# Kernel optimization log

Hardware: AMD Instinct MI355X
Metric: run time of the kernel (lower is better)

The kernel has to match this reference:

```python
"""One inference step (DEPTH layers) of a hybrid decoder trunk: Griffin-style parallel gated merge of
a causal multi-scale pooling mixer (PoolFormer) and a multi-scale retention mixer (RetNet), each
widened with a SiLU gate path, wrapped in sandwich RMSNorm and adaLN shift/scale/gate conditioning.

Inputs:
  x_prompt  (BATCH, SEQ, D_MODEL)           new sequences, positions 0..SEQ-1
  x_sample  (DEC_BATCH, DEC_SEQ, D_MODEL)   new tokens at positions PAST_LEN..PAST_LEN+DEC_SEQ-1
  state_pool (DEPTH, DEC_BATCH, POOL_BUF, D_POOL)       last 15 pooling-branch input rows
  state_ret  (DEPTH, DEC_BATCH, N_HEADS, HEAD_DK, HEAD_DV) retention recurrent state
  c_prompt (BATCH, D_MODEL), c_sample (DEC_BATCH, D_MODEL)  conditioning vectors
  weights (leading DEPTH axis)
Returns tuple:
  (y_prompt (BATCH, SEQ, D_MODEL),
   y_sample (DEC_BATCH, DEC_SEQ, D_MODEL),
   new_state_pool_prompt (DEPTH, BATCH, POOL_BUF, D_POOL),
   new_state_ret_prompt  (DEPTH, BATCH, N_HEADS, HEAD_DK, HEAD_DV),
   new_state_pool_sample (DEPTH, DEC_BATCH, POOL_BUF, D_POOL),
   new_state_ret_sample  (DEPTH, DEC_BATCH, N_HEADS, HEAD_DK, HEAD_DV))
"""
import jax, jax.numpy as jnp
from jax import lax

D_MODEL = 2048
BATCH = 4
SEQ = 2048
DEPTH = 1
DEC_BATCH = 128
DEC_SEQ = 1
PAST_LEN = 16384

D_POOL = D_MODEL // 2
POOL_WINDOWS = (2, 4, 8, 16)
POOL_GROUPS = len(POOL_WINDOWS)
POOL_GROUP_DIM = D_POOL // POOL_GROUPS
POOL_BUF = max(POOL_WINDOWS) - 1
N_HEADS = 8
HEAD_DK = D_MODEL // 16
HEAD_DV = D_MODEL // 8
D_QK = N_HEADS * HEAD_DK
D_V = N_HEADS * HEAD_DV
CHUNK = 128
ROPE_BASE = 10000.0
EPS = 1e-6
D_IN = 2 * D_POOL + 2 * D_QK + 2 * D_V
SPLITS = (D_POOL, 2 * D_POOL, 2 * D_POOL + D_QK, 2 * D_POOL + 2 * D_QK, 2 * D_POOL + 2 * D_QK + D_V)


def rmsnorm(x, g):
    xf = x.astype(jnp.float32)
    xf = xf * lax.rsqrt(jnp.mean(xf * xf, axis=-1, keepdims=True) + EPS)
    return xf * g.astype(jnp.float32)


def rotary(x, start):
    T = x.shape[1]
    half = HEAD_DK // 2
    inv = ROPE_BASE ** (-jnp.arange(half, dtype=jnp.float32) / half)
    pos = start + jnp.arange(T, dtype=jnp.float32)
    ang = pos[:, None] * inv[None, :]
    cos = jnp.cos(ang)[None, :, None, :]
    sin = jnp.sin(ang)[None, :, None, :]
    x1, x2 = x[..., :half], x[..., half:]
    return jnp.concatenate([x1 * cos - x2 * sin, x1 * sin + x2 * cos], axis=-1)


def pool_mixer(xa, buf, start, pool_w, pool_scale):
    B, T, _ = xa.shape
    P = POOL_BUF
    ext = jnp.concatenate([buf.astype(jnp.float32), xa.astype(jnp.float32)], axis=1)
    cs = jnp.concatenate([jnp.zeros((B, 1, D_POOL), jnp.float32), jnp.cumsum(ext, axis=1)], axis=1)
    pos = start + jnp.arange(T)
    outs = []
    for g, w in enumerate(POOL_WINDOWS):
        sl = slice(g * POOL_GROUP_DIM, (g + 1) * POOL_GROUP_DIM)
        win = cs[:, P + 1:P + 1 + T, sl] - cs[:, P + 1 - w:P + 1 - w + T, sl]
        cnt = jnp.minimum(pos + 1, w).astype(jnp.float32)[None, :, None]
        outs.append(win / cnt - ext[:, P:, sl])
    pooled = jnp.stack(outs, axis=2)
    mixed = jnp.einsum('btgc,gcd->btgd', pooled, pool_w).reshape(B, T, D_POOL) * pool_scale
    return mixed, ext[:, -POOL_BUF:]


def retention(q, k, v, S0):
    B, H, T, _ = q.shape
    C = min(CHUNK, T)
    NC = T // C
    lg = jnp.log1p(-jnp.power(2.0, -5.0 - jnp.arange(N_HEADS, dtype=jnp.float32)))
    idx = jnp.arange(C, dtype=jnp.float32)
    diff = idx[:, None] - idx[None, :]
    dmask = jnp.where(diff[None] >= 0, jnp.exp(jnp.maximum(diff, 0.0)[None] * lg[:, None, None]), 0.0)
    q_dec = jnp.exp((idx + 1.0)[None, :] * lg[:, None])[..., None]
    k_dec = jnp.exp((C - 1.0 - idx)[None, :] * lg[:, None])[..., None]
    chunk_dec = jnp.exp(C * lg)[:, None, None]

    def to_chunks(a):
        return jnp.moveaxis(a.reshape(B, H, NC, C, a.shape[-1]), 2, 0)

    def step(S, inp):
        qc, kc, vc = inp
        scores = jnp.einsum('bhld,bhmd->bhlm', qc, kc) * dmask
        o = jnp.einsum('bhlm,bhmv->bhlv', scores, vc) + jnp.einsum('bhld,bhdv->bhlv', qc * q_dec, S)
        S = chunk_dec * S + jnp.einsum('bhld,bhlv->bhdv', kc * k_dec, vc)
        return S, o

    S, o = lax.scan(step, S0, (to_chunks(q), to_chunks(k), to_chunks(v)))
    o = jnp.moveaxis(o, 0, 2).reshape(B, H, T, HEAD_DV)
    return o, S


def mixer_layer(x, c, buf, S0, start, ada_w, ada_b, g_pre, g_post, w_in, pool_w, pool_scale,
                gn_g, w_a_proj, w_b_proj, w_merge, b_merge, w_out):
    B, T, _ = x.shape
    mod = jax.nn.silu(c.astype(jnp.float32)) @ ada_w + ada_b
    shift, scale, gate = jnp.split(mod, 3, axis=-1)
    h = rmsnorm(x, g_pre) * (1.0 + scale[:, None]) + shift[:, None]
    z = h @ w_in
    a_x, a_g, q, k, v, b_g = jnp.split(z, SPLITS, axis=-1)
    y_a, new_buf = pool_mixer(a_x, buf, start, pool_w, pool_scale)
    y_a = y_a * jax.nn.silu(a_g)
    q = rotary(q.reshape(B, T, N_HEADS, HEAD_DK), start)
    k = rotary(k.reshape(B, T, N_HEADS, HEAD_DK), start) * (HEAD_DK ** -0.5)
    v = v.reshape(B, T, N_HEADS, HEAD_DV)
    o, S = retention(q.transpose(0, 2, 1, 3), k.transpose(0, 2, 1, 3), v.transpose(0, 2, 1, 3),
                     S0.astype(jnp.float32))
    o = o.transpose(0, 2, 1, 3)
    mu = jnp.mean(o, axis=-1, keepdims=True)
    var = jnp.mean(jnp.square(o - mu), axis=-1, keepdims=True)
    o = (o - mu) * lax.rsqrt(var + EPS) * gn_g
    y_b = o.reshape(B, T, D_V) * jax.nn.silu(b_g)
    ya = y_a @ w_a_proj
    yb = y_b @ w_b_proj
    gates = jax.nn.sigmoid(h @ w_merge + b_merge)
    g_a, g_b = jnp.split(gates, 2, axis=-1)
    out = rmsnorm((g_a * ya + g_b * yb) @ w_out, g_post)
    y = x.astype(jnp.float32) + gate[:, None] * out
    return y.astype(x.dtype), new_buf.astype(buf.dtype), S.astype(S0.dtype)


def setup_inputs(seed: int = 0) -> dict:
    key = jax.random.key(seed)
    ks = jax.random.split(key, 20)
    f32 = jnp.float32
    nrm = lambda k, shape, s: jax.random.normal(k, shape, f32) * s
    D = D_MODEL
    return {
        'x_prompt': nrm(ks[0], (BATCH, SEQ, D), 1.0),
        'x_sample': nrm(ks[1], (DEC_BATCH, DEC_SEQ, D), 1.0),
        'state_pool': nrm(ks[2], (DEPTH, DEC_BATCH, POOL_BUF, D_POOL), 1.0),
        'state_ret': nrm(ks[3], (DEPTH, DEC_BATCH, N_HEADS, HEAD_DK, HEAD_DV), 0.5),
        'c_prompt': nrm(ks[4], (BATCH, D), 1.0),
        'c_sample': nrm(ks[5], (DEC_BATCH, D), 1.0),
        'ada_w': nrm(ks[6], (DEPTH, D, 3 * D), 0.5 * D ** -0.5),
        'ada_b': nrm(ks[7], (DEPTH, 3 * D), 0.02),
        'g_pre': 1.0 + nrm(ks[8], (DEPTH, D), 0.02),
        'g_post': 1.0 + nrm(ks[9], (DEPTH, D), 0.02),
        'w_in': nrm(ks[10], (DEPTH, D, D_IN), D ** -0.5),
        'pool_w': nrm(ks[11], (DEPTH, POOL_GROUPS, POOL_GROUP_DIM, POOL_GROUP_DIM), POOL_GROUP_DIM ** -0.5),
        'pool_scale': 1.0 + nrm(ks[12], (DEPTH, D_POOL), 0.02),
        'gn_g': 1.0 + nrm(ks[13], (DEPTH, N_HEADS, HEAD_DV), 0.02),
        'w_a_proj': nrm(ks[14], (DEPTH, D_POOL, D), D_POOL ** -0.5),
        'w_b_proj': nrm(ks[15], (DEPTH, D_V, D), D_V ** -0.5),
        'w_merge': nrm(ks[16], (DEPTH, D, 2 * D), D ** -0.5),
        'b_merge': nrm(ks[17], (DEPTH, 2 * D), 0.02),
        'w_out': nrm(ks[18], (DEPTH, D, D), D ** -0.5),
    }


def reference(x_prompt, x_sample, state_pool, state_ret, c_prompt, c_sample, ada_w, ada_b, g_pre, g_post,
              w_in, pool_w, pool_scale, gn_g, w_a_proj, w_b_proj, w_merge, b_merge, w_out):
    xp, xs = x_prompt, x_sample
    pool_p, ret_p, pool_s, ret_s = [], [], [], []
    for l in range(DEPTH):
        params = (ada_w[l], ada_b[l], g_pre[l], g_post[l], w_in[l], pool_w[l], pool_scale[l], gn_g[l],
                  w_a_proj[l], w_b_proj[l], w_merge[l], b_merge[l], w_out[l])
        buf0 = jnp.zeros((xp.shape[0], POOL_BUF, D_POOL), state_pool.dtype)
        S00 = jnp.zeros((xp.shape[0], N_HEADS, HEAD_DK, HEAD_DV), state_ret.dtype)
        xp, bp, sp = mixer_layer(xp, c_prompt, buf0, S00, 0, *params)
        xs, bs, ss = mixer_layer(xs, c_sample, state_pool[l], state_ret[l], PAST_LEN, *params)
        pool_p.append(bp)
        ret_p.append(sp)
        pool_s.append(bs)
        ret_s.append(ss)
    new_pool_prompt = jnp.stack(pool_p, axis=0)
    new_ret_prompt = jnp.stack(ret_p, axis=0)
    new_pool_sample = jnp.stack(pool_s, axis=0)
    new_ret_sample = jnp.stack(ret_s, axis=0)
    return (xp, xs, new_pool_prompt, new_ret_prompt, new_pool_sample, new_ret_sample)
```

## Files before the change

kernel.hip:

```cpp
#include <hip/hip_runtime.h>
#include <cstdio>
#include <cstdint>

#ifndef PH_MASK
#define PH_MASK 511
#endif
#ifndef REP_PHASE
#define REP_PHASE -1
#define REP_N 1
#endif
#ifndef MK_N_LAUNCHES
#define MK_N_LAUNCHES 1
#endif

namespace pg8 {
#define PG8_LAS __attribute__((address_space(3)))
typedef unsigned short bf16_t;
typedef short bf16x8 __attribute__((ext_vector_type(8)));
typedef float f32x4 __attribute__((ext_vector_type(4)));
typedef unsigned u32x4 __attribute__((ext_vector_type(4)));
typedef unsigned u32x2 __attribute__((ext_vector_type(2)));
constexpr int BM = 256, BK = 64, HALF = 128, HTB = HALF * BK * 2  , STAGE_BYTES = 8 * HTB, NXCD = 8, WGM = 8;

__host__ __device__ __forceinline__ int lds_byte(int r, int c) { const int st = (r >> 4) * 2 + (c >> 5), rr = r & 15, cc = c & 31, ob = rr * 64 + cc * 2; return st * 1024 + (ob ^ (((ob >> 9) & 1) << 5)); }
// ... 361 lines not shown
            }
            return;
        }
        const int act = (cs >= ZC_GA) ? 2 : (((cs >= ZC_AG && cs < ZC_Q) || (cs >= ZC_BG)) ? 1 : 0);
        const int col = cs + 8 * fq;
        f32x4 bv[2];
#pragma unroll
        for (int n = 0; n < 2; ++n) bv[n] = (act == 2) ? *(const f32x4*)(bmerge + (col - ZC_GA) + 4 * n) : (f32x4){0.f, 0.f, 0.f, 0.f};
#pragma unroll
        for (int m = 0; m < NM; ++m) {
            const int row = row0 + m * 16;
            f32x4 v0 = a[m][0] + bv[0], v1 = a[m][1] + bv[1];
            if (act == 1) {
#pragma unroll
                for (int e = 0; e < 4; ++e) { v0[e] = silu_(v0[e]); v1[e] = silu_(v1[e]); }
            } else if (act == 2) {
#pragma unroll
                for (int e = 0; e < 4; ++e) { v0[e] = sigmoidf_(v0[e]); v1[e] = sigmoidf_(v1[e]); }
            }
            u32x4 w; w.x = cvt_pk_bf16(v0[0], v0[1]); w.y = cvt_pk_bf16(v0[2], v0[3]); w.z = cvt_pk_bf16(v1[0], v1[1]); w.w = cvt_pk_bf16(v1[2], v1[3]);
            bf16* dst = (cs < ZC_AG) ? AX + (size_t)row * DPOOL + col : (cs < ZC_Q) ? AG + (size_t)row * DPOOL + (col - ZC_AG) : (cs < ZC_BG) ? Vb + (size_t)hm_row(row, (cs - ZC_V) >> 8) * DV + (col & 255)
                      : (cs < ZC_GA) ? BG + (size_t)hm_row(row, (cs - ZC_BG) >> 8) * DV + (col & 255) : (cs < ZC_GB) ? GA + (size_t)row * DM + (col - ZC_GA) : GB + (size_t)row * DM + (col - ZC_GB);
            *(u32x4*)dst = w;
            if (cs < ZC_AG) {
                if (row < MP) { const int t = row & (SEQ - 1); if (t >= SEQ - 15) { float* o = out_pp + ((size_t)((row >> 11) * 15 + (t - (SEQ - 15)))) * DPOOL + col; *(f32x4*)o = v0; *(f32x4*)(o + 4) = v1; } }
                else if (row < MP + MS) { float* o = out_ps + ((size_t)((row - MP) * 15 + 14)) * DPOOL + col; *(f32x4*)o = v0; *(f32x4*)(o + 4) = v1; }
            }
        }
    }
    template <int NM> __device__ __forceinline__ void mid(pg8::f32x4 (&)[NM][2], int, int, int) const {}
};
struct EpiPool {
    static constexpr bool PERM = true; static constexpr int MID_T = 0;
    bf16* Y; const bf16* AG; const float* pscale;
    template <int NM> __device__ __forceinline__ void core(const pg8::f32x4 (&a)[NM][2], int row0, int cs, int fq) const {
        using namespace pg8;
        const int col = cs + 8 * fq;
        const f32x4 ps0 = *(const f32x4*)(pscale + col), ps1 = *(const f32x4*)(pscale + col + 4);
#pragma unroll
        for (int m = 0; m < NM; ++m) {
            const int row = row0 + m * 16;
            const u32x4 g = *(const u32x4*)(AG + (size_t)row * DPOOL + col);
            f32x4 v0 = a[m][0] * ps0, v1 = a[m][1] * ps1;
            v0[0] *= bf_lo(g.x); v0[1] *= bf_hi(g.x); v0[2] *= bf_lo(g.y); v0[3] *= bf_hi(g.y);
            v1[0] *= bf_lo(g.z); v1[1] *= bf_hi(g.z); v1[2] *= bf_lo(g.w); v1[3] *= bf_hi(g.w);
            u32x4 w; w.x = cvt_pk_bf16(v0[0], v0[1]); w.y = cvt_pk_bf16(v0[2], v0[3]); w.z = cvt_pk_bf16(v1[0], v1[1]); w.w = cvt_pk_bf16(v1[2], v1[3]);
            *(u32x4*)(Y + (size_t)row * LDY + col) = w;
        }
    }
    template <int NM> __device__ __forceinline__ void mid(pg8::f32x4 (&)[NM][2], int, int, int) const {}
};
struct EpiMerge {
    static constexpr bool PERM = true; static constexpr int MID_T = 16;
    bf16* O; const bf16* GA; const bf16* GB;
    template <int NM> __device__ __forceinline__ void mid(pg8::f32x4 (&a)[NM][2], int row0, int cs, int fq) const {
        using namespace pg8;
        const size_t zoff = (size_t)row0 * DM + cs + 8 * fq; const bf16* za = GA + zoff; const bf16* zb = GB + zoff;
        asm volatile("" : "+v"(za), "+v"(zb));
#pragma unroll
        for (int m = 0; m < NM; ++m) {
            const u32x4 ga = *(const u32x4*)(za + (size_t)(m * 16) * DM), gb = *(const u32x4*)(zb + (size_t)(m * 16) * DM);
            f32x4& v0 = a[m][0]; f32x4& v1 = a[m][1];
            v0[0] *= bf_lo(ga.x) * __builtin_amdgcn_rcpf(bf_lo(gb.x)); v0[1] *= bf_hi(ga.x) * __builtin_amdgcn_rcpf(bf_hi(gb.x)); v0[2] *= bf_lo(ga.y) * __builtin_amdgcn_rcpf(bf_lo(gb.y)); v0[3] *= bf_hi(ga.y) * __builtin_amdgcn_rcpf(bf_hi(gb.y));
            v1[0] *= bf_lo(ga.z) * __builtin_amdgcn_rcpf(bf_lo(gb.z)); v1[1] *= bf_hi(ga.z) * __builtin_amdgcn_rcpf(bf_hi(gb.z)); v1[2] *= bf_lo(ga.w) * __builtin_amdgcn_rcpf(bf_lo(gb.w)); v1[3] *= bf_hi(ga.w) * __builtin_amdgcn_rcpf(bf_hi(gb.w));
            if (m & 1) asm volatile("" ::: "memory");
        }
    }
    template <int NM> __device__ __forceinline__ void core(const pg8::f32x4 (&a)[NM][2], int row0, int cs, int fq) const {
        using namespace pg8;
        const int col = cs + 8 * fq;
#pragma unroll
        for (int m = 0; m < NM; ++m) {
            const int row = row0 + m * 16;
            const u32x4 g = *(const u32x4*)(GB + (size_t)row * DM + col);
            f32x4 v0 = a[m][0], v1 = a[m][1];
            v0[0] *= bf_lo(g.x); v0[1] *= bf_hi(g.x); v0[2] *= bf_lo(g.y); v0[3] *= bf_hi(g.y);
            v1[0] *= bf_lo(g.z); v1[1] *= bf_hi(g.z); v1[2] *= bf_lo(g.w); v1[3] *= bf_hi(g.w);
            u32x4 w; w.x = cvt_pk_bf16(v0[0], v0[1]); w.y = cvt_pk_bf16(v0[2], v0[3]); w.z = cvt_pk_bf16(v1[0], v1[1]); w.w = cvt_pk_bf16(v1[2], v1[3]);
            *(u32x4*)(O + (size_t)row * DM + col) = w;
        }
    }
};
struct EpiOut {
    static constexpr bool PERM = false; static constexpr int MID_T = 0;
    float* out; float* ss;
    template <int NM> __device__ __forceinline__ void core(const pg8::f32x4 (&a)[NM][2], int row0, int cs, int fq) const {
        using namespace pg8;
#pragma unroll
        for (int m = 0; m < NM; ++m) {
            const int row = row0 + m * 16;
            float s = 0.f;
#pragma unroll
            for (int n = 0; n < 2; ++n) { const f32x4 v = a[m][n]; s += (v[0] * v[0] + v[1] * v[1]) + (v[2] * v[2] + v[3] * v[3]); }
            s += __shfl_xor(s, 16); s += __shfl_xor(s, 32);
            if (fq == 0) ss[(size_t)row * 64 + (cs >> 5)] = s;
            if (row < MP + MS) {
                float* rowp = out + (row < MP ? O_YP + (size_t)row * DM : O_YS + (size_t)(row - MP) * DM) + cs + 4 * fq;
#pragma unroll
                for (int n = 0; n < 2; ++n) *(f32x4*)(rowp + n * 16) = a[m][n];
            }
        }
    }
    template <int NM> __device__ __forceinline__ void mid(pg8::f32x4 (&)[NM][2], int, int, int) const {}
};

__device__ __forceinline__ int rot_row(int n) { const int L = n & 127, hf = L >> 6, j = L & 63; return (n & ~127) + 32 * (j >> 4) + 8 * ((j >> 2) & 3) + 4 * hf + (j & 3); }
__device__ __forceinline__ void p0_transpose_item(const float* W, int N, bf16* WT, int ldw, int row_off, int koff, int rot_lo, int rot_hi, LAS float* scr, int item, int lane) {
    const int nblk = N / 32, kb = item / nblk, nb = item % nblk, k0 = 64 * kb, n0 = 32 * nb;
#pragma unroll 8
    for (int i = 0; i < 32; ++i) { const int kk = 2 * i + (lane >> 5); scr[kk * 33 + (lane & 31)] = __builtin_nontemporal_load(W + (size_t)(k0 + kk) * N + n0 + (lane & 31)); }
    LDS_WAIT(); asm volatile("" ::: "memory");
    const int c = lane & 7;
#pragma unroll
    for (int j = 0; j < 4; ++j) { const int n = (lane >> 3) + 8 * j; const LAS float* s = scr + (8 * c) * 33 + n;
        v4u o; o.x = pk2(s[0 * 33], s[1 * 33]); o.y = pk2(s[2 * 33], s[3 * 33]); o.z = pk2(s[4 * 33], s[5 * 33]); o.w = pk2(s[6 * 33], s[7 * 33]);
        int nn = n0 + n; if (nn >= rot_lo && nn < rot_hi) nn = rot_row(nn);
        *(GAS v4u*)(WT + (size_t)(row_off + nn) * ldw + koff + k0 + 8 * c) = o; }
    LDS_WAIT(); asm volatile("" ::: "memory");
}
__device__ __forceinline__ void p0_mod_item(Frame& F, int strip) {
    const int n0 = strip * 32, lane = F.lane, fr = lane & 15, fq = lane >> 4, wave = F.wave;
    f32x4 acc[9][2];
#pragma unroll
    for (int a = 0; a < 9; ++a) { acc[a][0] = (f32x4){0.f, 0.f, 0.f, 0.f}; acc[a][1] = (f32x4){0.f, 0.f, 0.f, 0.f}; }
    for (int ks = 0; ks < 8; ++ks) {
        const int k0 = wave * 256 + ks * 32 + 8 * fq;
        bf16x8 bfr[2];
#pragma unroll
        for (int nt = 0; nt < 2; ++nt) {
            float w[8];
#pragma unroll
            for (int j = 0; j < 8; ++j) w[j] = __builtin_nontemporal_load(F.ada_w + (size_t)(k0 + j) * 6144 + n0 + 16 * nt + fr);
            v4u p; p.x = pk2(w[0], w[1]); p.y = pk2(w[2], w[3]); p.z = pk2(w[4], w[5]); p.w = pk2(w[6], w[7]);
            bfr[nt] = __builtin_bit_cast(bf16x8, p);
        }
#pragma unroll
        for (int mt = 0; mt < 9; ++mt) {
            const int row = 16 * mt + fr;
            f32x4 a0 = (f32x4){0.f, 0.f, 0.f, 0.f}, a1 = a0;
            if (row < 132) { const float* cp = (row < 4 ? F.c_p + (size_t)row * DM : F.c_s + (size_t)(row - 4) * DM) + k0; a0 = *(const f32x4*)cp; a1 = *(const f32x4*)(cp + 4); }
            v4u p; p.x = pk2(silu_(a0[0]), silu_(a0[1])); p.y = pk2(silu_(a0[2]), silu_(a0[3])); p.z = pk2(silu_(a1[0]), silu_(a1[1])); p.w = pk2(silu_(a1[2]), silu_(a1[3]));
            const bf16x8 afr = __builtin_bit_cast(bf16x8, p);
            acc[mt][0] = __builtin_amdgcn_mfma_f32_16x16x32_bf16(afr, bfr[0], acc[mt][0], 0, 0, 0);
            acc[mt][1] = __builtin_amdgcn_mfma_f32_16x16x32_bf16(afr, bfr[1], acc[mt][1], 0, 0, 0);
        }
    }
    LAS float* red = (LAS float*)F.lds;
    for (int w = 0; w < 8; ++w) {
        if (wave == w) {
#pragma unroll
            for (int mt = 0; mt < 9; ++mt)
#pragma unroll
                for (int nt = 0; nt < 2; ++nt)
#pragma unroll
                    for (int r = 0; r < 4; ++r) { const int idx = (16 * mt + 4 * fq + r) * 32 + 16 * nt + fr; if (w == 0) red[idx] = acc[mt][nt][r]; else red[idx] += acc[mt][nt][r]; }
        }
        __syncthreads();
    }
    for (int i = F.tid; i < 132 * 32; i += NWAVES * 64) { const int r = i >> 5, cc = i & 31; F.mod[(size_t)r * 6144 + n0 + cc] = red[i] + F.ada_b[n0 + cc]; }
    __syncthreads();
}
__device__ __forceinline__ void rope_entry(int prow, int i, float* cosT, float* sinT) {
    double th = 1.0, bs = 0.8659643233600653;
    for (int e = i; e; e >>= 1) { if (e & 1) th *= bs; bs *= bs; }
    const double t2 = th * th; double c = 1.0, s = th, tc = 1.0, ts = th;
#pragma unroll 1
    for (int n = 1; n <= 12; ++n) { tc *= -t2 / (double)((2 * n - 1) * (2 * n)); c += tc; ts *= -t2 / (double)((2 * n) * (2 * n + 1)); s += ts; }
    const int pos = prow < SEQ ? prow : PAST;
    double rc = 1.0, rs = 0.0, bc = c, bn = s;
    for (int e = pos; e; e >>= 1) { if (e & 1) { const double t = rc * bc - rs * bn; rs = rc * bn + rs * bc; rc = t; } const double t = bc * bc - bn * bn; bn = 2.0 * bc * bn; bc = t; }
    cosT[prow * 64 + i] = (float)rc; sinT[prow * 64 + i] = (float)rs;
}
__device__ __forceinline__ void p0_prologue(Frame& F) {
    if (F.vcu < 192) for (int s = F.vcu; s < 192; s += F.G) p0_mod_item(F, s);
    LAS float* scr = (LAS float*)(F.lds + RING_OFF + F.wave * 16384);
    const int gw = F.vcu * NWAVES + F.wave, NGW = F.G * NWAVES;
    constexpr int I_IN = 32 * 256, I_MG = 32 * 128, I_A = 16 * 64, I_B = 32 * 64, I_O = 32 * 64, I_P = 4 * 8;
    constexpr int NITEMS = I_IN + I_MG + I_A + I_B + I_O + 4 * I_P;
    for (int it = gw; it < NITEMS; it += NGW) {
        int r = it;
        if (r < I_IN) { p0_transpose_item(F.w_in, DIN, F.Wcat, DM, 0, 0, ZC_Q, ZC_V, scr, r, F.lane); continue; } r -= I_IN;
        if (r < I_MG) { p0_transpose_item(F.w_merge, 4096, F.Wcat, DM, DIN, 0, 0, 0, scr, r, F.lane); continue; } r -= I_MG;
        if (r < I_A) { p0_transpose_item(F.w_a, DM, F.Wab, LDY, 0, 0, 0, 0, scr, r, F.lane); continue; } r -= I_A;
        if (r < I_B) { p0_transpose_item(F.w_b, DM, F.Wab, LDY, 0, 1024, 0, 0, scr, r, F.lane); continue; } r -= I_B;
        if (r < I_O) { p0_transpose_item(F.w_out, DM, F.Wout, DM, 0, 0, 0, 0, scr, r, F.lane); continue; } r -= I_O;
        { const int g = r / I_P; p0_transpose_item(F.pool_w + (size_t)g * 65536, 256, F.PoolW, 256, g * 256, 0, 0, 0, scr, r % I_P, F.lane); }
    }
    const int gt = F.vcu * (NWAVES * 64) + F.tid, NGT = F.G * NWAVES * 64;
    for (int e = gt; e < 2049 * 64; e += NGT) rope_entry(e >> 6, e & 63, F.ropec, F.ropes);
}

__device__ __forceinline__ void h_row(Frame& F, const float* xrow, const float* modrow, bf16* orow) {
    const GAS f32x4* xr = (const GAS f32x4*)xrow + F.lane;
    f32x4 v[8]; float s = 0.f;
#pragma unroll
    for (int j = 0; j < 8; ++j) { v[j] = xr[64 * j]; s += (v[j].x * v[j].x + v[j].y * v[j].y) + (v[j].z * v[j].z + v[j].w * v[j].w); }
    const float rstd = 1.0f / sqrtf(wave_sum(s) * (1.0f / DM) + EPS);
    GAS v2u* o8 = (GAS v2u*)orow + F.lane;
#pragma unroll
    for (int j = 0; j < 8; ++j) {
        const int col = 4 * F.lane + 256 * j;
        const f32x4 g = *(const f32x4*)(F.g_pre + col), sh = *(const f32x4*)(modrow + col), sc = *(const f32x4*)(modrow + DM + col);
        const f32x4 o = v[j] * rstd * g * (sc + 1.0f) + sh;
        v2u w; w.x = pk2(o.x, o.y); w.y = pk2(o.z, o.w); o8[64 * j] = w;
    }
}

__device__ __forceinline__ unsigned off_a(unsigned row, unsigned ch) { return 2048u * (row >> 3) + 512u * (ch >> 2) + 64u * (row & 7) + 16u * ((ch & 3) ^ ((row >> 2) & 3)); }
struct RowA { unsigned e, d; };
struct TrA { unsigned t0, t1; };
__device__ __forceinline__ RowA row_addr(unsigned lane) { RowA r; r.e = off_a(lane & 31, lane >> 5); r.d = off_a(lane & 31, 2 + (lane >> 5)) - r.e; return r; }
__device__ __forceinline__ TrA tr_addr(unsigned lane) { const unsigned h = lane >> 5, blk = (lane >> 4) & 1, q = (lane & 15) >> 2, p = lane & 3; TrA t;
    t.t0 = off_a(8 * h + q, 2 * blk + (p >> 1)) + 8 * (p & 1); t.t1 = off_a(8 * h + 4 + q, 2 * blk + (p >> 1)) + 8 * (p & 1); return t; }
__device__ __forceinline__ bf16x8 frag_row(const LAS unsigned char* img, const RowA& ra, int s) { return *(const LAS bf16x8*)(img + (ra.e + (unsigned)(s & 1) * ra.d + 512u * (unsigned)(s >> 1))); }
__device__ __forceinline__ bf16x8 frag_tr(const LAS unsigned char* img, const TrA& ta, int c, int ks) {
    const s16x4 lo = __builtin_bit_cast(s16x4, __builtin_amdgcn_ds_read_tr16_b64_v4i16((LAS s16x4*)(img + ta.t0 + 512 * c + 4096 * ks)));
    const s16x4 hi = __builtin_bit_cast(s16x4, __builtin_amdgcn_ds_read_tr16_b64_v4i16((LAS s16x4*)(img + ta.t1 + 512 * c + 4096 * ks)));
    return __builtin_shufflevector(lo, hi, 0, 1, 2, 3, 4, 5, 6, 7);
}
#define MFMA32(a, b, c) __builtin_amdgcn_mfma_f32_32x32x16_bf16((a), (b), (c), 0, 0, 0)
__device__ __forceinline__ int crow(int reg, int h) { return (reg & 3) + 8 * (reg >> 2) + 4 * h; }

__device__ __forceinline__ void ret_ab_unit(Frame& F, int unit) {
    const int bh = unit >> 3, dh = (unit >> 2) & 1, dq = unit & 3, b = bh >> 3, h = bh & 7, lane = fresh_lane(), wave = F.wave, hh = lane >> 5, tid_ = wave * 64 + lane;
    const float lg = lg2gamma(h);
    const float cdec = __builtin_amdgcn_exp2f(128.0f * lg);
    const int di = wave & 1, dj = (wave >> 1) & 1;
    const TrA ta = tr_addr(lane);
    f32x16 acc;
#pragma unroll
    for (int e = 0; e < 16; ++e) acc[e] = 0.f;
    const bf16* Kh = F.Kb + (size_t)bh * SEQ * DK + dh * 64; const bf16* Vh = F.Vb + (size_t)bh * SEQ * DV + dq * 64;
    v4u r0[4], r1[4];
#define AB_LOAD(c, R) do { _Pragma("unroll") for (int i = 0; i < 2; ++i) { const int n = tid_ + 512 * i, row = n >> 3, ch = n & 7; const size_t tr_ = (size_t)((c) * 128 + row); \
        R[i] = *(const GAS v4u*)(Kh + tr_ * DK + ch * 8); R[2 + i] = *(const GAS v4u*)(Vh + tr_ * DV + ch * 8); } } while (0)
#define AB_STORE(buf, R) do { _Pragma("unroll") for (int i = 0; i < 2; ++i) { const int n = tid_ + 512 * i, row = n >> 3, ch = n & 7; \
        const float d = __builtin_amdgcn_exp2f((float)(127 - row) * lg); v4u kk = R[i]; \
        kk.x = pk2(bflo(kk.x) * d, bfhi(kk.x) * d); kk.y = pk2(bflo(kk.y) * d, bfhi(kk.y) * d); kk.z = pk2(bflo(kk.z) * d, bfhi(kk.z) * d); kk.w = pk2(bflo(kk.w) * d, bfhi(kk.w) * d); \
        const unsigned o = (unsigned)(buf) * 65536u + (unsigned)(row >> 5) * 8192u + off_a(row & 31, ch); \
        *(LAS v4u*)(F.lds + o) = kk; *(LAS v4u*)(F.lds + 32768u + o) = R[2 + i]; } } while (0)
#define AB_STEP(c, RC, RN) do { \
        if ((c) + 2 < 16) AB_LOAD((c) + 2, RC); \
        if (wave < 4) { \
            if ((c) > 0) { v4u w0, w1; w0.x = pk2(acc[0], acc[1]); w0.y = pk2(acc[2], acc[3]); w0.z = pk2(acc[4], acc[5]); w0.w = pk2(acc[6], acc[7]); \
                w1.x = pk2(acc[8], acc[9]); w1.y = pk2(acc[10], acc[11]); w1.z = pk2(acc[12], acc[13]); w1.w = pk2(acc[14], acc[15]); \
                bf16* sn = F.SN + ((((size_t)(bh * 16 + (c)) * 32 + (2 * dh + di) * 8 + (2 * dq + dj)) * 64 + lane) * 16); \
                *(GAS v4u*)sn = w0; *(GAS v4u*)(sn + 8) = w1; } \
            _Pragma("unroll") for (int e = 0; e < 16; ++e) acc[e] *= cdec; \
            const LAS unsigned char* kb = F.lds + ((c) & 1) * 65536; const LAS unsigned char* vb = kb + 32768; \
            _Pragma("unroll") for (int kk = 0; kk < 8; ++kk) acc = MFMA32(frag_tr(kb + (kk >> 1) * 8192, ta, di, kk & 1), frag_tr(vb + (kk >> 1) * 8192, ta, dj, kk & 1), acc); \
        } \
        if ((c) + 1 < 16) AB_STORE(((c) + 1) & 1, RN); \
        __syncthreads(); } while (0)
    AB_LOAD(0, r0); AB_LOAD(1, r1); AB_STORE(0, r0); __syncthreads();
#pragma unroll 1
    for (int c = 0; c < 16; c += 2) { AB_STEP(c, r0, r1); AB_STEP(c + 1, r1, r0); }
#undef AB_LOAD
#undef AB_STORE
#undef AB_STEP
    if (wave < 4) {
        float* so = F.out + O_RP + (size_t)bh * (DK * DV);
        const int dv = 64 * dq + 32 * dj + (lane & 31);
#pragma unroll
        for (int e = 0; e < 16; ++e) so[(size_t)(64 * dh + 32 * di + crow(e, hh)) * DV + dv] = acc[e];
    }
}

__device__ __forceinline__ void pooled_prompt(Frame& F, int it0, int it1) {
    for (int it = it0 + F.tid; it < it1; it += NWAVES * 64) {
        const int row = it >> 7, q = it & 127, t = row & (SEQ - 1), w = 2 << (q >> 5), cnt = (t + 1 < w) ? t + 1 : w;
// ... 150 lines not shown
#pragma unroll
            for (int s2 = 0; s2 < 2; ++s2) { const bf16x8 a = QFRAG(i, s2);
#pragma unroll
                for (int j = 0; j < 4; ++j) O[j] = MFMA32(a, __builtin_bit_cast(bf16x8, sf[i][s2][j]), O[j]); }
#pragma unroll
        for (int i = 0; i < 2; ++i)
#pragma unroll
            for (int s2 = 0; s2 < 2; ++s2)
#pragma unroll
                for (int j = 0; j < 4; ++j) sf[i][s2][j] = *(const GAS v4u*)(snb + (size_t)((i + 2) * 8 + 4 * wh + j) * 1024 + 8 * s2);
    }
    __syncthreads();
    for (int kk = 0; kk < 2 * (ti + 1); ++kk) {
        const bf16x8 a = frag_row(Ki + ti * 8192, ra, kk);
        const LAS unsigned char* vimg = Vi + ((kk >> 1) * 2 + wh) * 8192;
#pragma unroll
        for (int j = 0; j < 4; ++j) O[j] = MFMA32(a, frag_tr(vimg, ta, j, kk & 1), O[j]);
    }
    if (c > 0) {
#pragma unroll
        for (int i = 0; i < 2; ++i)
#pragma unroll
            for (int s2 = 0; s2 < 2; ++s2) { const bf16x8 a = QFRAG(i + 2, s2);
#pragma unroll
                for (int j = 0; j < 4; ++j) O[j] = MFMA32(a, __builtin_bit_cast(bf16x8, sf[i][s2][j]), O[j]); }
    }
#undef QFRAG
    LAS float* st = (LAS float*)(F.lds + STAT_OFF);
    float mu[16], rs[16];
#pragma unroll
    for (int e = 0; e < 16; ++e) {
        const float f = __builtin_amdgcn_exp2f((float)(crow(e, hh) + 32 * ti + 1) * lg);
        float s = 0.f;
#pragma unroll
        for (int j = 0; j < 4; ++j) { O[j][e] *= f; s += O[j][e]; }
        s += __shfl_xor(s, 1); s += __shfl_xor(s, 2); s += __shfl_xor(s, 4); s += __shfl_xor(s, 8); s += __shfl_xor(s, 16);
        if (l31 == 0) st[(32 * ti + crow(e, hh)) * 2 + wh] = s;
    }
    __syncthreads();
#pragma unroll
    for (int e = 0; e < 16; ++e) { const int r = 32 * ti + crow(e, hh); mu[e] = (st[r * 2] + st[r * 2 + 1]) * (1.0f / DV); }
#pragma unroll
    for (int e = 0; e < 16; ++e) {
        float s = 0.f;
#pragma unroll
        for (int j = 0; j < 4; ++j) { O[j][e] -= mu[e]; s += O[j][e] * O[j][e]; }
        s += __shfl_xor(s, 1); s += __shfl_xor(s, 2); s += __shfl_xor(s, 4); s += __shfl_xor(s, 8); s += __shfl_xor(s, 16);
        if (l31 == 0) st[256 + (32 * ti + crow(e, hh)) * 2 + wh] = s;
    }
    __syncthreads();
#pragma unroll
    for (int e = 0; e < 16; ++e) { const int r = 32 * ti + crow(e, hh); rs[e] = 1.0f / sqrtf((st[256 + r * 2] + st[256 + r * 2 + 1]) * (1.0f / DV) + EPS); }
    LAS float* T = (LAS float*)F.lds;
#pragma unroll
    for (int j = 0; j < 4; ++j) {
        const float g = F.gn_g[h * DV + 128 * wh + 32 * j + l31];
#pragma unroll
        for (int e = 0; e < 16; ++e) T[(32 * ti + crow(e, hh)) * 256 + 128 * wh + 32 * j + l31] = O[j][e] * rs[e] * g;
    }
    __syncthreads();
    {
        v4u bg[8];
#pragma unroll
        for (int i = 0; i < 8; ++i) { const int n = tid_ + 512 * i; bg[i] = *(const GAS v4u*)(Bg + (size_t)n * 8); }
#pragma unroll
        for (int i = 0; i < 8; ++i) { const int n = tid_ + 512 * i, row = n >> 5, ch = n & 31;
            const f32x4 t0 = *(const LAS f32x4*)(T + row * 256 + ch * 8), t1 = *(const LAS f32x4*)(T + row * 256 + ch * 8 + 4);
            v4u o; o.x = pk2(t0.x * bflo(bg[i].x), t0.y * bfhi(bg[i].x)); o.y = pk2(t0.z * bflo(bg[i].y), t0.w * bfhi(bg[i].y));
            o.z = pk2(t1.x * bflo(bg[i].z), t1.y * bfhi(bg[i].z)); o.w = pk2(t1.z * bflo(bg[i].w), t1.w * bfhi(bg[i].w));
            *(GAS v4u*)(F.YAB + (size_t)(rowbase + row) * LDY + 1024 + h * DV + ch * 8) = o; }
    }
    __syncthreads();
}


constexpr int CW_Q = 8192;
__device__ __forceinline__ int wg_ticket(Frame& F, int q, int n) {
    __syncthreads();
    if (F.tid == 0) F.MISC[16] = __hip_atomic_fetch_add((unsigned*)(F.ctl + CW_Q + 64 * q), (unsigned)n, __ATOMIC_RELAXED, __HIP_MEMORY_SCOPE_AGENT);
    __syncthreads();
    return (int)F.MISC[16];
}

__device__ __forceinline__ void final_row(Frame& F, const float* xrow, float* yrow, const float* ssrow, const float* gaterow) {
    const float s = ssrow[F.lane];
    const float rstd = 1.0f / sqrtf(wave_sum(s) * (1.0f / DM) + EPS);
#pragma unroll
    for (int j = 0; j < 8; ++j) {
        const int col = 4 * F.lane + 256 * j;
        const f32x4 x = __builtin_nontemporal_load((const f32x4*)(xrow + col)), o = __builtin_nontemporal_load((const f32x4*)(yrow + col)), g = *(const f32x4*)(F.g_post + col), gt = *(const f32x4*)(gaterow + col);
        __builtin_nontemporal_store(x + gt * (o * rstd * g), (f32x4*)(yrow + col));
    }
}

struct Args { const float* in[19]; float* out; unsigned char* ws; int ph_lo, ph_hi; };
constexpr int N_PHASES = 9;
__global__ void __launch_bounds__(NWAVES * 64, 2) hybrid_fwd(Args args) {
    extern __shared__ __attribute__((aligned(16))) unsigned char lds[];
    Frame F;
    F.lds = (LAS unsigned char*)lds;
    F.MISC = (volatile LAS unsigned*)(F.lds + MISC_OFF);
    F.wave = __builtin_amdgcn_readfirstlane((int)threadIdx.x >> 6); F.lane = fresh_lane(); F.tid = F.wave * 64 + F.lane;
    F.G = gridDim.x; { const int bx = blockIdx.x; F.vcu = (F.G % 8 == 0) ? (bx % 8) * (F.G / 8) + bx / 8 : bx; }
    unsigned char* ws = args.ws;
    F.ctl = (gu32*)(ws + WS_CTL);
    F.x_p = args.in[0]; F.x_s = args.in[1]; F.st_pool = args.in[2]; F.st_ret = args.in[3]; F.c_p = args.in[4]; F.c_s = args.in[5]; F.ada_w = args.in[6]; F.ada_b = args.in[7];
    F.g_pre = args.in[8]; F.g_post = args.in[9]; F.w_in = args.in[10]; F.pool_w = args.in[11]; F.pool_scale = args.in[12]; F.gn_g = args.in[13]; F.w_a = args.in[14]; F.w_b = args.in[15];
    F.w_merge = args.in[16]; F.b_merge = args.in[17]; F.w_out = args.in[18]; F.out = args.out;
    F.ropec = (float*)(ws + WS_ROPE); F.ropes = F.ropec + 2049 * 64; F.mod = (float*)(ws + WS_MOD); F.ss = (float*)(ws + WS_SS);
    F.Wcat = (bf16*)(ws + WS_WCAT); F.Wab = (bf16*)(ws + WS_WAB); F.Wout = (bf16*)(ws + WS_WOUT); F.PoolW = (bf16*)(ws + WS_POOLW);
    F.H = (bf16*)(ws + WS_H); F.AX = (bf16*)(ws + WS_AX); F.AG = (bf16*)(ws + WS_AG); F.Qb = (bf16*)(ws + WS_Q); F.Kb = (bf16*)(ws + WS_K); F.Vb = (bf16*)(ws + WS_V); F.BG = (bf16*)(ws + WS_BG); F.GA = (bf16*)(ws + WS_GA); F.GB = (bf16*)(ws + WS_GB); F.YAB = (bf16*)(ws + WS_YAB); F.POOLED = (bf16*)(ws + WS_POOLED); F.SN = (bf16*)(ws + WS_SN); F.MB = (bf16*)(ws + WS_MB);
    for (int u = F.tid; u < (LDS_BYTES - LDSCTL_OFF) / 4; u += NWAVES * 64) ((LAS unsigned*)(F.lds + LDSCTL_OFF))[u] = 0u;
    __syncthreads();
    const int lo = args.ph_lo, hi = args.ph_hi;
    XcdBarrier bar; bar.bar = (unsigned*)(F.ctl + CW_BAR); bar.x = 0; bar.st = nullptr; bar.wave = F.wave;
    if (hi - lo > 1) bar = xcd_barrier_post((unsigned*)(F.ctl + CW_BAR), F.MISC + 8, F.wave);
#define IN(k) (lo <= (k) && (k) < hi)
#define PHASE_BEGIN() do { F.lane = fresh_lane(); F.tid = F.wave * 64 + F.lane; } while (0)
#define SEAM(k) do { if (IN(k) && IN((k) + 1)) xcd_barrier(bar); } while (0)
    const int gw = F.vcu * NWAVES + F.wave, NGW = F.G * NWAVES;

    if (((PH_MASK >> 0) & 1) && IN(0)) for (int rep_ = 0; rep_ < (REP_PHASE == 0 ? REP_N : 1); ++rep_) { PHASE_BEGIN(); p0_prologue(F); } SEAM(0);

    if (((PH_MASK >> 1) & 1) && IN(1)) for (int rep_ = 0; rep_ < (REP_PHASE == 1 ? REP_N : 1); ++rep_) { PHASE_BEGIN();
        for (int m = gw; m < MP + MS; m += NGW) {
            const float* xr = m < MP ? F.x_p + (size_t)m * DM : F.x_s + (size_t)(m - MP) * DM;
            const float* mr = F.mod + (size_t)(m < MP ? (m >> 11) : 4 + (m - MP)) * 6144;
            h_row(F, xr, mr, F.H + (size_t)m * DM);
        }
    } SEAM(1);

    if (((PH_MASK >> 2) & 1) && IN(2)) for (int rep_ = 0; rep_ < (REP_PHASE == 2 ? REP_N : 1); ++rep_) { PHASE_BEGIN();
        EpiZ E{F.AX, F.AG, F.Qb, F.Kb, F.Vb, F.BG, F.GA, F.GB, F.b_merge, F.ropec, F.ropes, F.out + O_PP, F.out + O_PS};
        pg8::Gemm gs{F.H + (size_t)MP * DM, F.Wcat, DM, DM, DM, 0}; pg8::sgemm_phase<EpiZ>(F.lds + RING_OFF, gs, MP, LDZ / 64, F.vcu, F.G, E, F.tid);
    } SEAM(2);

    if (((PH_MASK >> 3) & 1) && IN(3)) for (int rep_ = 0; rep_ < (REP_PHASE == 3 ? REP_N : 1); ++rep_) { PHASE_BEGIN();
        pg8::Gemm g{F.H, F.Wcat, DM, DM, DM, 0};
        EpiZ E{F.AX, F.AG, F.Qb, F.Kb, F.Vb, F.BG, F.GA, F.GB, F.b_merge, F.ropec, F.ropes, F.out + O_PP, F.out + O_PS};
        const int n1 = 1 + (F.vcu % 5);
        { pg8::RangeOrder S; S.init(MP, LDZ, F.G, (int)blockIdx.x); S.i0 = 0; S.i1 = n1;
          pg8::gemm_phase<EpiZ, pg8::RangeOrder, true, true>(F.lds + RING_OFF, g, S, E, F.tid); }
        PHASE_BEGIN();
        { const int per = (MS * NH + F.G - 1) / F.G; const int f0 = F.vcu * per; if (f0 < MS * NH) ret_sample_items(F, f0, (f0 + per <= MS * NH) ? per : MS * NH - f0); }
        PHASE_BEGIN();
        { pg8::RangeOrder S; S.init(MP, LDZ, F.G, (int)blockIdx.x); S.i0 = n1; S.i1 = 1 << 20;
          pg8::gemm_phase<EpiZ, pg8::RangeOrder, true, true>(F.lds + RING_OFF, g, S, E, F.tid); }
    } SEAM(3);

    if (((PH_MASK >> 4) & 1) && IN(4)) for (int rep_ = 0; rep_ < (REP_PHASE == 4 ? REP_N : 1); ++rep_) { PHASE_BEGIN();
        for (int u = F.vcu; u < 256; u += F.G) ret_ab_unit(F, u);
        PHASE_BEGIN();
        { const int gw512 = F.vcu; for (int k = gw512; k < 2048 + 32; k += F.G) { if (k < 2048) pooled_prompt(F, k * 512, k * 512 + 512); else pooled_sample(F, (k - 2048) * 512, (k - 2048) * 512 + 512); } }
    } SEAM(4);

    if (((PH_MASK >> 5) & 1) && IN(5)) for (int rep_ = 0; rep_ < (REP_PHASE == 5 ? REP_N : 1); ++rep_) { PHASE_BEGIN();
        { pg8::Gemm g{F.POOLED, F.PoolW, 256, DPOOL, 256, 512}; pg8::StaticOrder S; S.init(MT, DPOOL, F.G, (int)blockIdx.x);
          EpiPool E{F.YAB, F.AG, F.pool_scale};
          pg8::gemm_phase<EpiPool, pg8::StaticOrder, true, true>(F.lds + RING_OFF, g, S, E, F.tid); }
        PHASE_BEGIN();
        for (;;) { const int t = wg_ticket(F, 4 * rep_ + 3, 1); if (t >= 512) break; ret_c_unit(F, t); }
    } SEAM(5);

    if (((PH_MASK >> 6) & 1) && IN(6)) for (int rep_ = 0; rep_ < (REP_PHASE == 6 ? REP_N : 1); ++rep_) { PHASE_BEGIN();
        pg8::Gemm g{F.YAB, F.Wab, LDY, LDY, LDY, 0}; pg8::StaticOrder S; S.init(MP, DM, F.G, (int)blockIdx.x);
        EpiMerge E{F.MB, F.GA, F.GB};
        pg8::gemm_phase<EpiMerge, pg8::StaticOrder, true, true>(F.lds + RING_OFF, g, S, E, F.tid);
        PHASE_BEGIN();
        { pg8::Gemm gs{F.YAB + (size_t)MP * LDY, F.Wab, LDY, LDY, LDY, 0}; pg8::sgemm_phase<EpiMerge>(F.lds + RING_OFF, gs, MP, DM / 64, F.vcu, F.G, E, F.tid); }
    } SEAM(6);

    if (((PH_MASK >> 7) & 1) && IN(7)) for (int rep_ = 0; rep_ < (REP_PHASE == 7 ? REP_N : 1); ++rep_) { PHASE_BEGIN();
        pg8::Gemm g{F.MB, F.Wout, DM, DM, DM, 0}; pg8::StaticOrder S; S.init(MP, DM, F.G, (int)blockIdx.x);
        EpiOut E{F.out, F.ss};
        pg8::gemm_phase<EpiOut, pg8::StaticOrder, true, true>(F.lds + RING_OFF, g, S, E, F.tid);
        PHASE_BEGIN();
        { pg8::Gemm gs{F.MB + (size_t)MP * DM, F.Wout, DM, DM, DM, 0}; pg8::sgemm_phase<EpiOut>(F.lds + RING_OFF, gs, MP, DM / 64, F.vcu, F.G, E, F.tid); }
    } SEAM(7);

    if (((PH_MASK >> 8) & 1) && IN(8)) for (int rep_ = 0; rep_ < (REP_PHASE == 8 ? REP_N : 1); ++rep_) { PHASE_BEGIN();
        for (int m = gw; m < MP + MS; m += NGW) {
            const float* xr = m < MP ? F.x_p + (size_t)m * DM : F.x_s + (size_t)(m - MP) * DM;
            float* yr = F.out + (m < MP ? O_YP + (size_t)m * DM : O_YS + (size_t)(m - MP) * DM);
            const float* gr = F.mod + (size_t)(m < MP ? (m >> 11) : 4 + (m - MP)) * 6144 + 2 * DM;
            final_row(F, xr, yr, F.ss + (size_t)m * 64, gr);
        }
    }
#undef IN
#undef SEAM
}

extern "C" void kernel_launch(void* const* d_in, const int* in_sizes, int n_in, void* d_out, int out_size, void* d_ws, size_t ws_size, hipStream_t stream) {
    static int grid = 0;
    if (grid == 0) {
        if (n_in != 19 || ws_size < WS_END) { fprintf(stderr, "kernel_launch: unexpected inputs (n_in %d, ws %zu)\n", n_in, ws_size); grid = -1; return; }
        int dev = 0, cus = 0, per_cu = 0;
        if (hipGetDevice(&dev) != hipSuccess || hipDeviceGetAttribute(&cus, hipDeviceAttributeMultiprocessorCount, dev) != hipSuccess) { grid = -1; return; }
        if (hipFuncSetAttribute((const void*)hybrid_fwd, hipFuncAttributeMaxDynamicSharedMemorySize, LDS_BYTES) != hipSuccess) { fprintf(stderr, "kernel_launch: hipFuncSetAttribute failed\n"); grid = -1; return; }
        if (hipOccupancyMaxActiveBlocksPerMultiprocessor(&per_cu, (const void*)hybrid_fwd, NWAVES * 64, LDS_BYTES) != hipSuccess || per_cu < 1) { fprintf(stderr, "kernel_launch: occupancy query says %d\n", per_cu); per_cu = 1; }
        (void)hipGetLastError();
        grid = cus;
    }
    if (grid < 0) return;
    (void)hipMemsetAsync((char*)d_ws + WS_CTL, 0, CTL_ZERO_BYTES, stream);
    Args a{};
    for (int i = 0; i < 19; ++i) a.in[i] = (const float*)d_in[i];
    a.out = (float*)d_out; a.ws = (unsigned char*)d_ws;
    if (MK_N_LAUNCHES == 1) { a.ph_lo = 0; a.ph_hi = N_PHASES; hipLaunchKernelGGL(hybrid_fwd, dim3(grid), dim3(NWAVES * 64), LDS_BYTES, stream, a); }
    else for (int p = 0; p < N_PHASES; ++p) { a.ph_lo = p; a.ph_hi = p + 1; hipLaunchKernelGGL(hybrid_fwd, dim3(grid), dim3(NWAVES * 64), LDS_BYTES, stream, a); }
}
```

Measured before the change: 876.4 us.

## Stage out-projection in bf16 scratch and defer late weight transposes to phase 3

The out-projection epilogue now writes a bf16 permuted intermediate into the H scratch buffer instead of fp32 rows in the output. The final residual pass then reads that bf16 intermediate and writes fp32 output once, which cuts the intermediate write and read traffic in half. Separately, the transposes of w_a, w_b, w_out and pool weights move out of the prologue into phase 3, just before the Z GEMM, so they overlap with other work instead of lengthening the serial prologue. The out-projection result is now rounded to bf16 before the final normalization, which adds a small precision loss. It also relies on H being free by phase 7 and on the moved transposes finishing before their consumers.

```diff
diff --git a/kernel.hip b/kernel.hip
--- a/kernel.hip
+++ b/kernel.hip
@@ -467,8 +467,8 @@
     }
 };
 struct EpiOut {
-    static constexpr bool PERM = false; static constexpr int MID_T = 0;
-    float* out; float* ss;
+    static constexpr bool PERM = true; static constexpr int MID_T = 0;
+    bf16* O2; float* ss;
     template <int NM> __device__ __forceinline__ void core(const pg8::f32x4 (&a)[NM][2], int row0, int cs, int fq) const {
         using namespace pg8;
 #pragma unroll
@@ -479,11 +479,9 @@
             for (int n = 0; n < 2; ++n) { const f32x4 v = a[m][n]; s += (v[0] * v[0] + v[1] * v[1]) + (v[2] * v[2] + v[3] * v[3]); }
             s += __shfl_xor(s, 16); s += __shfl_xor(s, 32);
             if (fq == 0) ss[(size_t)row * 64 + (cs >> 5)] = s;
-            if (row < MP + MS) {
-                float* rowp = out + (row < MP ? O_YP + (size_t)row * DM : O_YS + (size_t)(row - MP) * DM) + cs + 4 * fq;
-#pragma unroll
-                for (int n = 0; n < 2; ++n) *(f32x4*)(rowp + n * 16) = a[m][n];
-            }
+            const f32x4 v0 = a[m][0], v1 = a[m][1];
+            u32x4 w; w.x = cvt_pk_bf16(v0[0], v0[1]); w.y = cvt_pk_bf16(v0[2], v0[3]); w.z = cvt_pk_bf16(v1[0], v1[1]); w.w = cvt_pk_bf16(v1[2], v1[3]);
+            *(u32x4*)(O2 + (size_t)row * DM + cs + 8 * fq) = w;
         }
     }
     template <int NM> __device__ __forceinline__ void mid(pg8::f32x4 (&)[NM][2], int, int, int) const {}
@@ -556,13 +554,14 @@
     for (int e = pos; e; e >>= 1) { if (e & 1) { const double t = rc * bc - rs * bn; rs = rc * bn + rs * bc; rc = t; } const double t = bc * bc - bn * bn; bn = 2.0 * bc * bn; bc = t; }
     cosT[prow * 64 + i] = (float)rc; sinT[prow * 64 + i] = (float)rs;
 }
-__device__ __forceinline__ void p0_prologue(Frame& F) {
-    if (F.vcu < 192) for (int s = F.vcu; s < 192; s += F.G) p0_mod_item(F, s);
+__device__ __forceinline__ void p0_prologue(Frame& F, const bool late) {
+    if (!late && F.vcu < 192) for (int s = F.vcu; s < 192; s += F.G) p0_mod_item(F, s);
     LAS float* scr = (LAS float*)(F.lds + RING_OFF + F.wave * 16384);
     const int gw = F.vcu * NWAVES + F.wave, NGW = F.G * NWAVES;
     constexpr int I_IN = 32 * 256, I_MG = 32 * 128, I_A = 16 * 64, I_B = 32 * 64, I_O = 32 * 64, I_P = 4 * 8;
     constexpr int NITEMS = I_IN + I_MG + I_A + I_B + I_O + 4 * I_P;
-    for (int it = gw; it < NITEMS; it += NGW) {
+    const int it_lo = late ? I_IN + I_MG : 0, it_hi = late ? NITEMS : I_IN + I_MG;
+    for (int it = it_lo + gw; it < it_hi; it += NGW) {
         int r = it;
         if (r < I_IN) { p0_transpose_item(F.w_in, DIN, F.Wcat, DM, 0, 0, ZC_Q, ZC_V, scr, r, F.lane); continue; } r -= I_IN;
         if (r < I_MG) { p0_transpose_item(F.w_merge, 4096, F.Wcat, DM, DIN, 0, 0, 0, scr, r, F.lane); continue; } r -= I_MG;
@@ -571,6 +570,7 @@
         if (r < I_O) { p0_transpose_item(F.w_out, DM, F.Wout, DM, 0, 0, 0, 0, scr, r, F.lane); continue; } r -= I_O;
         { const int g = r / I_P; p0_transpose_item(F.pool_w + (size_t)g * 65536, 256, F.PoolW, 256, g * 256, 0, 0, 0, scr, r % I_P, F.lane); }
     }
+    if (late) return;
     const int gt = F.vcu * (NWAVES * 64) + F.tid, NGT = F.G * NWAVES * 64;
     for (int e = gt; e < 2049 * 64; e += NGT) rope_entry(e >> 6, e & 63, F.ropec, F.ropes);
 }
@@ -887,14 +887,18 @@
     return (int)F.MISC[16];
 }
 
-__device__ __forceinline__ void final_row(Frame& F, const float* xrow, float* yrow, const float* ssrow, const float* gaterow) {
+__device__ __forceinline__ void final_row(Frame& F, const float* xrow, const bf16* orow, float* ywr, const float* ssrow, const float* gaterow) {
     const float s = ssrow[F.lane];
     const float rstd = 1.0f / sqrtf(wave_sum(s) * (1.0f / DM) + EPS);
 #pragma unroll
-    for (int j = 0; j < 8; ++j) {
-        const int col = 4 * F.lane + 256 * j;
-        const f32x4 x = __builtin_nontemporal_load((const f32x4*)(xrow + col)), o = __builtin_nontemporal_load((const f32x4*)(yrow + col)), g = *(const f32x4*)(F.g_post + col), gt = *(const f32x4*)(gaterow + col);
-        __builtin_nontemporal_store(x + gt * (o * rstd * g), (f32x4*)(yrow + col));
+    for (int j = 0; j < 4; ++j) {
+        const int col = 8 * F.lane + 512 * j;
+        const v4u o = __builtin_nontemporal_load((const v4u*)(orow + col));
+        const f32x4 x0 = __builtin_nontemporal_load((const f32x4*)(xrow + col)), x1 = __builtin_nontemporal_load((const f32x4*)(xrow + col + 4));
+        const f32x4 g0 = *(const f32x4*)(F.g_post + col), g1 = *(const f32x4*)(F.g_post + col + 4), t0 = *(const f32x4*)(gaterow + col), t1 = *(const f32x4*)(gaterow + col + 4);
+        const f32x4 o0 = (f32x4){bflo(o.x), bfhi(o.x), bflo(o.y), bfhi(o.y)}, o1 = (f32x4){bflo(o.z), bfhi(o.z), bflo(o.w), bfhi(o.w)};
+        __builtin_nontemporal_store(x0 + t0 * (o0 * rstd * g0), (f32x4*)(ywr + col));
+        __builtin_nontemporal_store(x1 + t1 * (o1 * rstd * g1), (f32x4*)(ywr + col + 4));
     }
 }
 
@@ -925,7 +929,7 @@
 #define SEAM(k) do { if (IN(k) && IN((k) + 1)) xcd_barrier(bar); } while (0)
     const int gw = F.vcu * NWAVES + F.wave, NGW = F.G * NWAVES;
 
-    if (((PH_MASK >> 0) & 1) && IN(0)) for (int rep_ = 0; rep_ < (REP_PHASE == 0 ? REP_N : 1); ++rep_) { PHASE_BEGIN(); p0_prologue(F); } SEAM(0);
+    if (((PH_MASK >> 0) & 1) && IN(0)) for (int rep_ = 0; rep_ < (REP_PHASE == 0 ? REP_N : 1); ++rep_) { PHASE_BEGIN(); p0_prologue(F, false); } SEAM(0);
 
     if (((PH_MASK >> 1) & 1) && IN(1)) for (int rep_ = 0; rep_ < (REP_PHASE == 1 ? REP_N : 1); ++rep_) { PHASE_BEGIN();
         for (int m = gw; m < MP + MS; m += NGW) {
@@ -949,6 +953,8 @@
         PHASE_BEGIN();
         { const int per = (MS * NH + F.G - 1) / F.G; const int f0 = F.vcu * per; if (f0 < MS * NH) ret_sample_items(F, f0, (f0 + per <= MS * NH) ? per : MS * NH - f0); }
         PHASE_BEGIN();
+        p0_prologue(F, true); __syncthreads();
+        PHASE_BEGIN();
         { pg8::RangeOrder S; S.init(MP, LDZ, F.G, (int)blockIdx.x); S.i0 = n1; S.i1 = 1 << 20;
           pg8::gemm_phase<EpiZ, pg8::RangeOrder, true, true>(F.lds + RING_OFF, g, S, E, F.tid); }
     } SEAM(3);
@@ -977,7 +983,7 @@
 
     if (((PH_MASK >> 7) & 1) && IN(7)) for (int rep_ = 0; rep_ < (REP_PHASE == 7 ? REP_N : 1); ++rep_) { PHASE_BEGIN();
         pg8::Gemm g{F.MB, F.Wout, DM, DM, DM, 0}; pg8::StaticOrder S; S.init(MP, DM, F.G, (int)blockIdx.x);
-        EpiOut E{F.out, F.ss};
+        EpiOut E{F.H, F.ss};
         pg8::gemm_phase<EpiOut, pg8::StaticOrder, true, true>(F.lds + RING_OFF, g, S, E, F.tid);
         PHASE_BEGIN();
         { pg8::Gemm gs{F.MB + (size_t)MP * DM, F.Wout, DM, DM, DM, 0}; pg8::sgemm_phase<EpiOut>(F.lds + RING_OFF, gs, MP, DM / 64, F.vcu, F.G, E, F.tid); }
@@ -988,7 +994,7 @@
             const float* xr = m < MP ? F.x_p + (size_t)m * DM : F.x_s + (size_t)(m - MP) * DM;
             float* yr = F.out + (m < MP ? O_YP + (size_t)m * DM : O_YS + (size_t)(m - MP) * DM);
             const float* gr = F.mod + (size_t)(m < MP ? (m >> 11) : 4 + (m - MP)) * 6144 + 2 * DM;
-            final_row(F, xr, yr, F.ss + (size_t)m * 64, gr);
+            final_row(F, xr, F.H + (size_t)m * DM, yr, F.ss + (size_t)m * 64, gr);
         }
     }
 #undef IN
```

After: 870.9 us. Within noise of the previous version (-0.6%).
